# Kernel optimization log

Measured on AMD Instinct MI355X. Metric: run time of the kernel, lower is better.

The kernel has to match this reference:

```python
"""Hybrid YOCO-style decoder trunk: stick-breaking self-attention layers, then sliding-window GQA layers with attention sinks that share one K/V.

Inputs:  x (BATCH, SEQ, D_MODEL) float32 plus learned parameters (see setup_inputs).
Output:  (BATCH, SEQ, D_MODEL) float32.

Layers 0..N_A-1 : x += StickBreakingAttn(RMSNorm(x)); x += SqReLU-MLP(RMSNorm(x))
shared K/V      : K, V = RMSNorm(x) @ W_kv + b_kv, from the stream after the last A layer (incl. its MLP)
Layers N_A..    : x += SWA-GQA-with-sinks(RMSNorm(x); shared K, V; T5 relative bias); x += SqReLU-MLP(RMSNorm(x))
final RMSNorm.
"""
import math
import jax, jax.numpy as jnp
from jax import lax

D_MODEL = 1024
BATCH = 8
SEQ = 4096
DEPTH = 4

N_A_LAYERS = DEPTH // 2
N_B_LAYERS = DEPTH - N_A_LAYERS

HEAD_DIM = 64
SB_HEADS = D_MODEL // HEAD_DIM
SWA_Q_HEADS = D_MODEL // HEAD_DIM
SWA_KV_HEADS = SWA_Q_HEADS // 8
SWA_GROUP = SWA_Q_HEADS // SWA_KV_HEADS
WINDOW = 128
BLOCK = 128
D_FF = 4 * D_MODEL
NUM_BUCKETS = 32
MAX_EXACT = NUM_BUCKETS // 2
MAX_DISTANCE = 128
EPS = 1e-5
NEG_INF = -1e30


def rmsnorm(x, g):
    xf = x.astype(jnp.float32)
    y = xf * lax.rsqrt(jnp.mean(xf * xf, axis=-1, keepdims=True) + EPS)
    return (y * g.astype(jnp.float32)).astype(x.dtype)


def sq_relu_mlp(x, w_up, w_down):
    u = jax.nn.relu(x @ w_up)
    return (u * u) @ w_down


def stick_breaking_attention(x, w_qkv, w_o):
    """A[t,s] = beta_ts * prod_{s<j<t}(1-beta_tj), beta = sigmoid(q.k/sqrt(d)), s < t only; o_t = sum_s A[t,s] v_s."""
    b, s_len, _ = x.shape
    nb = s_len // BLOCK
    scale = 1.0 / math.sqrt(HEAD_DIM)
    q, k, v = jnp.split(x @ w_qkv, 3, axis=-1)
    q = q.reshape(b, nb, BLOCK, SB_HEADS, HEAD_DIM).transpose(1, 0, 3, 2, 4)
    k = k.reshape(b, s_len, SB_HEADS, HEAD_DIM).transpose(0, 2, 1, 3)
    v = v.reshape(b, s_len, SB_HEADS, HEAD_DIM).transpose(0, 2, 1, 3)
    key_pos = jnp.arange(s_len)

    def one_block(args):
        q_blk, blk = args
        z = jnp.einsum('bhqd,bhkd->bhqk', q_blk, k, preferred_element_type=jnp.float32) * scale
        q_pos = blk * BLOCK + jnp.arange(BLOCK)
        causal = key_pos[None, :] < q_pos[:, None]
        log_1m = jnp.where(causal, jax.nn.log_sigmoid(-z), 0.0)
        after = lax.cumsum(log_1m, axis=3, reverse=True) - log_1m
        w = jnp.where(causal, jnp.exp(jax.nn.log_sigmoid(z) + after), 0.0)
        return jnp.einsum('bhqk,bhkd->bhqd', w.astype(v.dtype), v)

    o = lax.map(one_block, (q, jnp.arange(nb)))
    o = o.transpose(1, 0, 3, 2, 4).reshape(b, s_len, SB_HEADS * HEAD_DIM)
    return o @ w_o


def t5_bucket(n):
    """Causal T5 bucketing of distance n = t - s >= 0 into NUM_BUCKETS log-spaced buckets."""
    nf = jnp.maximum(n, 1).astype(jnp.float32)
    large = MAX_EXACT + (jnp.log(nf / MAX_EXACT) / math.log(MAX_DISTANCE / MAX_EXACT)
                         * (NUM_BUCKETS - MAX_EXACT)).astype(jnp.int32)
    large = jnp.minimum(large, NUM_BUCKETS - 1)
    return jnp.where(n < MAX_EXACT, n, large)


def band_distance():
    qi = jnp.arange(BLOCK)[:, None]
    kj = jnp.arange(2 * BLOCK)[None, :]
    return qi + BLOCK - kj


def relative_bias_band(rel_bias):
    bucket = t5_bucket(jnp.maximum(band_distance(), 0))
    bias = rel_bias.astype(jnp.float32)[bucket]
    return bias.transpose(2, 0, 1).reshape(SWA_KV_HEADS, SWA_GROUP, BLOCK, 2 * BLOCK)


def band_valid(nb):
    dist = band_distance()
    key_pos = jnp.arange(nb)[:, None, None] * BLOCK - BLOCK + jnp.arange(2 * BLOCK)[None, None, :]
    return (dist >= 0) & (dist < WINDOW) & (key_pos >= 0)


def to_band(t):
    """(B,S,G,dh) -> (B,nb,2*BLOCK,G,dh): keys of previous and current block for each query block."""
    b, s_len, g, dh = t.shape
    nb = s_len // BLOCK
    prev = jnp.pad(t, ((0, 0), (BLOCK, 0), (0, 0), (0, 0)))[:, :s_len].reshape(b, nb, BLOCK, g, dh)
    cur = t.reshape(b, nb, BLOCK, g, dh)
    return jnp.concatenate([prev, cur], axis=2)


def shared_kv(h, kv_norm, w_kv, b_kv):
    b, s_len, _ = h.shape
    kv = rmsnorm(h, kv_norm) @ w_kv + b_kv
    k, v = jnp.split(kv, 2, axis=-1)
    k = k.reshape(b, s_len, SWA_KV_HEADS, HEAD_DIM)
    v = v.reshape(b, s_len, SWA_KV_HEADS, HEAD_DIM)
    return to_band(k), to_band(v)


def swa_sink_attention(x, k_band, v_band, w_q, b_q, sinks, w_o, b_o, bias_band, valid):
    """Sliding-window GQA; softmax over window keys plus one learned sink logit per head."""
    b, s_len, _ = x.shape
    nb = s_len // BLOCK
    scale = 1.0 / math.sqrt(HEAD_DIM)
    q = (x @ w_q + b_q).reshape(b, nb, BLOCK, SWA_KV_HEADS, SWA_GROUP, HEAD_DIM)
    s = jnp.einsum('bnqgrd,bnkgd->bngrqk', q, k_band, preferred_element_type=jnp.float32) * scale
    s = s + bias_band[None, None]
    s = jnp.where(valid[None, :, None, None], s, NEG_INF)
    sink = jnp.broadcast_to(sinks.astype(jnp.float32).reshape(SWA_KV_HEADS, SWA_GROUP, 1, 1),
                            s.shape[:-1] + (1,))
    p = jax.nn.softmax(jnp.concatenate([s, sink], axis=-1), axis=-1)[..., :-1]
    o = jnp.einsum('bngrqk,bnkgd->bnqgrd', p.astype(v_band.dtype), v_band)
    return o.reshape(b, s_len, SWA_Q_HEADS * HEAD_DIM) @ w_o + b_o


def setup_inputs(seed: int = 0) -> dict:
    key = jax.random.key(seed)
    ks = jax.random.split(key, 20)
    f32 = jnp.float32

    def nrm(k, shape, fan_in):
        return jax.random.normal(k, shape, f32) * fan_in ** -0.5

    def gain(k, shape):
        return 1.0 + 0.02 * jax.random.normal(k, shape, f32)

    kv_width = 2 * SWA_KV_HEADS * HEAD_DIM
    return {
        "x": jax.random.normal(ks[0], (BATCH, SEQ, D_MODEL), f32),
        "a_norm": gain(ks[1], (N_A_LAYERS, D_MODEL)),
        "a_wqkv": nrm(ks[2], (N_A_LAYERS, D_MODEL, 3 * SB_HEADS * HEAD_DIM), D_MODEL),
        "a_wo": nrm(ks[3], (N_A_LAYERS, SB_HEADS * HEAD_DIM, D_MODEL), SB_HEADS * HEAD_DIM),
        "kv_norm": gain(ks[4], (D_MODEL,)),
        "w_kv": nrm(ks[5], (D_MODEL, kv_width), D_MODEL),
        "b_kv": 0.02 * jax.random.normal(ks[6], (kv_width,), f32),
        "b_norm": gain(ks[7], (N_B_LAYERS, D_MODEL)),
        "b_wq": nrm(ks[8], (N_B_LAYERS, D_MODEL, SWA_Q_HEADS * HEAD_DIM), D_MODEL),
        "b_bq": 0.02 * jax.random.normal(ks[9], (N_B_LAYERS, SWA_Q_HEADS * HEAD_DIM), f32),
        "b_sinks": 0.5 * jax.random.normal(ks[10], (N_B_LAYERS, SWA_Q_HEADS), f32),
        "b_wo": nrm(ks[11], (N_B_LAYERS, SWA_Q_HEADS * HEAD_DIM, D_MODEL), SWA_Q_HEADS * HEAD_DIM),
        "b_bo": 0.02 * jax.random.normal(ks[12], (N_B_LAYERS, D_MODEL), f32),
        "rel_bias": 0.5 * jax.random.normal(ks[13], (NUM_BUCKETS, SWA_Q_HEADS), f32),
        "mlp_norm": gain(ks[14], (DEPTH, D_MODEL)),
        "mlp_up": nrm(ks[15], (DEPTH, D_MODEL, D_FF), D_MODEL),
        "mlp_down": nrm(ks[16], (DEPTH, D_FF, D_MODEL), D_FF),
        "final_norm": gain(ks[17], (D_MODEL,)),
    }


def reference(x, a_norm, a_wqkv, a_wo, kv_norm, w_kv, b_kv, b_norm, b_wq, b_bq, b_sinks,
              b_wo, b_bo, rel_bias, mlp_norm, mlp_up, mlp_down, final_norm):
    nb = x.shape[1] // BLOCK
    bias_band = relative_bias_band(rel_bias)
    valid = band_valid(nb)
    h = x
    k_band = v_band = None
    for layer in range(DEPTH):
        if layer < N_A_LAYERS:
            h = h + stick_breaking_attention(rmsnorm(h, a_norm[layer]), a_wqkv[layer], a_wo[layer])
        else:
            j = layer - N_A_LAYERS
            if j == 0:
                k_band, v_band = shared_kv(h, kv_norm, w_kv, b_kv)
            h = h + swa_sink_attention(rmsnorm(h, b_norm[j]), k_band, v_band, b_wq[j], b_bq[j],
                                       b_sinks[j], b_wo[j], b_bo[j], bias_band, valid)
        h = h + sq_relu_mlp(rmsnorm(h, mlp_norm[layer]), mlp_up[layer], mlp_down[layer])
    return rmsnorm(h, final_norm)
```

## Files before the change

kernel.hip:

```cpp
#include <hip/hip_runtime.h>
#include <hip/hip_cooperative_groups.h>
#include <cstdio>
#include <cstdint>
namespace cg = cooperative_groups;
namespace pg8 {
#define PG8_LAS __attribute__((address_space(3)))
typedef unsigned short bf16_t;
typedef short bf16x8 __attribute__((ext_vector_type(8)));
typedef float f32x4 __attribute__((ext_vector_type(4)));
typedef unsigned u32x4 __attribute__((ext_vector_type(4)));
constexpr int BM = 256, BK = 64, HALF = 128, HTB = HALF * BK * 2  , STAGE_BYTES = 8 * HTB, NXCD = 8, WGM = 8;

__host__ __device__ __forceinline__ int lds_byte(int r, int c) { const int st = (r >> 4) * 2 + (c >> 5), rr = r & 15, cc = c & 31, ob = rr * 64 + cc * 2; return st * 1024 + (ob ^ (((ob >> 9) & 1) << 5)); }
__host__ __device__ __forceinline__ void stage_rc(int b, int& R, int& C) { const int st = b / 1024, sb = b % 1024, swz = sb ^ (((sb >> 9) & 1) << 5); R = (st >> 1) * 16 + swz / 64; C = (st & 1) * 32 + (swz % 64) / 2; }
__host__ __device__ __forceinline__ int perm32(int rho) { const int n = rho >> 4, i = rho & 15; return 8 * (i >> 2) + 4 * n + (i & 3); }

struct Unit { int pm, pn; };
struct Gemm { const bf16_t* A; const bf16_t* Bt; int M, N, K; };

struct StaticOrder {
    int nM, nN, nwg, G, c;
    __host__ __device__ void init(int M, int N, int G_, int c_) { nM = M / BM; nN = N / BM; nwg = nM * nN; G = G_; c = c_; }
    __host__ __device__ bool next(int i, Unit& u) const {
        const long L = (long)i * G + c; if (L >= nwg) return false;
        int wgid = (int)L; { const int q = nwg / NXCD, r = nwg % NXCD, xcd = wgid % NXCD, off = wgid / NXCD; wgid = (xcd < r ? xcd * (q + 1) : r * (q + 1) + (xcd - r) * q) + off; }
        const int nig = WGM * nN, gid = wgid / nig, fm = gid * WGM, gsz = (nM - fm) < WGM ? (nM - fm) : WGM;
        u.pm = fm + ((wgid % nig) % gsz); u.pn = (wgid % nig) / gsz; return true;
    }
    __device__ __forceinline__ void a_ready(const Unit&) const {}
    __device__ __forceinline__ void done(const Unit&) const {}
};

__device__ __forceinline__ unsigned cvt_pk_bf16(float lo, float hi) { unsigned r; asm volatile("v_cvt_pk_bf16_f32 %0, %1, %2" : "=v"(r) : "v"(lo), "v"(hi)); return r; }
typedef float f32x2 __attribute__((ext_vector_type(2)));
typedef unsigned u32x2 __attribute__((ext_vector_type(2)));
constexpr float RMS_EPS = 1e-5f;
constexpr int DM = 1024, SEQ = 4096, FF = 4096;
__device__ __forceinline__ float rstd_of(float ssq) { return 1.0f / sqrtf(ssq * (1.0f / 1024.0f) + RMS_EPS); }
__device__ __forceinline__ unsigned short bf1(float v) { return (unsigned short)(cvt_pk_bf16(v, 0.f) & 0xffffu); }

struct EpiQKV {
    static constexpr bool PERM = true, AFTER_DRAIN = false;
    bf16_t* Q; bf16_t* K; bf16_t* VT; const float* ssq;
    __device__ __forceinline__ void operator()(const f32x4 (&acc)[2][2][4][2], const Unit& u, int wr, int wc, int fr, int fq) const {
        const int row0 = u.pm * BM + wr * 64 + fr;
        const int t = u.pn >> 2, col0 = (u.pn & 3) * BM + wc * 32 + 8 * fq;
        if (t < 2) {
            bf16_t* base = t == 0 ? Q : K;
#pragma unroll
            for (int ai = 0; ai < 2; ++ai)
#pragma unroll
                for (int m = 0; m < 4; ++m) { const int row = row0 + ai * HALF + m * 16; const float rs = rstd_of(ssq[row]); bf16_t* rowp = base + (size_t)row * DM + col0;
#pragma unroll
                    for (int bj = 0; bj < 2; ++bj) { const f32x4 v0 = acc[ai][bj][m][0] * rs, v1 = acc[ai][bj][m][1] * rs; u32x4 w;
                        w.x = cvt_pk_bf16(v0[0], v0[1]); w.y = cvt_pk_bf16(v0[2], v0[3]); w.z = cvt_pk_bf16(v1[0], v1[1]); w.w = cvt_pk_bf16(v1[2], v1[3]);
                        *(u32x4*)(rowp + bj * HALF) = w; } }
        } else {
#pragma unroll
            for (int ai = 0; ai < 2; ++ai)
#pragma unroll
                for (int m = 0; m < 4; ++m) { asm volatile("" ::: "memory"); const int row = row0 + ai * HALF + m * 16; const float rs = rstd_of(ssq[row]); const int b = row >> 12, s = row & 4095;
                    bf16_t* cp = VT + ((size_t)(b * DM + col0)) * SEQ + s;
#pragma unroll
                    for (int bj = 0; bj < 2; ++bj)
#pragma unroll
                        for (int n = 0; n < 2; ++n)
#pragma unroll
                            for (int j = 0; j < 4; ++j) cp[(size_t)(bj * HALF + 4 * n + j) * SEQ] = bf1(acc[ai][bj][m][n][j] * rs); }
        }
    }
};

template <bool HAS_KV> struct EpiQB {
    static constexpr bool PERM = true, AFTER_DRAIN = false;
    bf16_t* Q; bf16_t* Ksh; bf16_t* VTsh; const float* bq; const float* bkv; const float* ssq;
    __device__ __forceinline__ void operator()(const f32x4 (&acc)[2][2][4][2], const Unit& u, int wr, int wc, int fr, int fq) const {
        const int row0 = u.pm * BM + wr * 64 + fr;
        if (!HAS_KV || u.pn < 4) {
            const int col0 = u.pn * BM + wc * 32 + 8 * fq;
#pragma unroll
            for (int ai = 0; ai < 2; ++ai)
#pragma unroll
                for (int m = 0; m < 4; ++m) { const int row = row0 + ai * HALF + m * 16; const float rs = rstd_of(ssq[row]); bf16_t* rowp = Q + (size_t)row * DM + col0;
#pragma unroll
                    for (int bj = 0; bj < 2; ++bj) { const f32x4 b0 = *(const f32x4*)(bq + col0 + bj * HALF), b1 = *(const f32x4*)(bq + col0 + bj * HALF + 4);
                        const f32x4 v0 = acc[ai][bj][m][0] * rs + b0, v1 = acc[ai][bj][m][1] * rs + b1; u32x4 w;
                        w.x = cvt_pk_bf16(v0[0], v0[1]); w.y = cvt_pk_bf16(v0[2], v0[3]); w.z = cvt_pk_bf16(v1[0], v1[1]); w.w = cvt_pk_bf16(v1[2], v1[3]);
                        *(u32x4*)(rowp + bj * HALF) = w; }
                    asm volatile("" ::: "memory"); }
        } else {
            const int c0 = wc * 32 + 8 * fq;
#pragma unroll
            for (int ai = 0; ai < 2; ++ai)
#pragma unroll
                for (int m = 0; m < 4; ++m) { const int row = row0 + ai * HALF + m * 16; const float rs = rstd_of(ssq[row]); const int b = row >> 12, s = row & 4095;
                    { const f32x4 b0 = *(const f32x4*)(bkv + c0), b1 = *(const f32x4*)(bkv + c0 + 4);
                      const f32x4 v0 = acc[ai][0][m][0] * rs + b0, v1 = acc[ai][0][m][1] * rs + b1; u32x4 w;
                      w.x = cvt_pk_bf16(v0[0], v0[1]); w.y = cvt_pk_bf16(v0[2], v0[3]); w.z = cvt_pk_bf16(v1[0], v1[1]); w.w = cvt_pk_bf16(v1[2], v1[3]);
                      *(u32x4*)(Ksh + (size_t)row * 128 + c0) = w; }
                    bf16_t* cp = VTsh + ((size_t)(b * 128 + c0)) * SEQ + s;
#pragma unroll
                    for (int n = 0; n < 2; ++n) { const f32x4 bb = *(const f32x4*)(bkv + 128 + c0 + 4 * n);
#pragma unroll
                        for (int j = 0; j < 4; ++j) cp[(size_t)(4 * n + j) * SEQ] = bf1(acc[ai][1][m][n][j] * rs + bb[j]); }
                    asm volatile("" ::: "memory"); }
        }
    }
};

struct EpiUp {
    static constexpr bool PERM = true, AFTER_DRAIN = false;
    bf16_t* U; const float* ssq;
    __device__ __forceinline__ void operator()(const f32x4 (&acc)[2][2][4][2], const Unit& u, int wr, int wc, int fr, int fq) const {
        const int row0 = u.pm * BM + wr * 64 + fr, col0 = u.pn * BM + wc * 32 + 8 * fq;
#pragma unroll
        for (int ai = 0; ai < 2; ++ai)
#pragma unroll
            for (int m = 0; m < 4; ++m) { const int row = row0 + ai * HALF + m * 16; const float rs = rstd_of(ssq[row]); bf16_t* rowp = U + (size_t)row * FF + col0;
#pragma unroll
                for (int bj = 0; bj < 2; ++bj) { f32x4 v0 = acc[ai][bj][m][0] * rs, v1 = acc[ai][bj][m][1] * rs;
#pragma unroll
                    for (int j = 0; j < 4; ++j) { const float a = fmaxf(v0[j], 0.f), b = fmaxf(v1[j], 0.f); v0[j] = a * a; v1[j] = b * b; }
                    u32x4 w; w.x = cvt_pk_bf16(v0[0], v0[1]); w.y = cvt_pk_bf16(v0[2], v0[3]); w.z = cvt_pk_bf16(v1[0], v1[1]); w.w = cvt_pk_bf16(v1[2], v1[3]);
                    *(u32x4*)(rowp + bj * HALF) = w; } }
    }
};

struct EpiResid {
    static constexpr bool PERM = false, AFTER_DRAIN = false;
    const float* base; float* out; bf16_t* hb; const float* bias; float* ssq_out;
    __device__ __forceinline__ void operator()(const f32x4 (&acc)[2][2][4][2], const Unit& u, int wr, int wc, int fr, int fq) const {
        const int row0 = u.pm * BM + wr * 64 + fr, col0 = u.pn * BM + wc * 32 + 4 * fq;
        f32x4 bv[2][2];
#pragma unroll
        for (int bj = 0; bj < 2; ++bj)
#pragma unroll
            for (int n = 0; n < 2; ++n) bv[bj][n] = bias ? *(const f32x4*)(bias + col0 + bj * HALF + n * 16) : (f32x4){0.f, 0.f, 0.f, 0.f};
#pragma unroll
        for (int ai = 0; ai < 2; ++ai)
#pragma unroll
            for (int m = 0; m < 4; ++m) { const int row = row0 + ai * HALF + m * 16; const size_t off = (size_t)row * DM + col0; float s = 0.f;
#pragma unroll
                for (int bj = 0; bj < 2; ++bj)
#pragma unroll
                    for (int n = 0; n < 2; ++n) { const f32x4 bs = *(const f32x4*)(base + off + bj * HALF + n * 16); const f32x4 v = bs + acc[ai][bj][m][n] + bv[bj][n];
                        *(f32x4*)(out + off + bj * HALF + n * 16) = v; u32x2 w; w.x = cvt_pk_bf16(v[0], v[1]); w.y = cvt_pk_bf16(v[2], v[3]);
                        *(u32x2*)(hb + off + bj * HALF + n * 16) = w; s += (v[0] * v[0] + v[1] * v[1]) + (v[2] * v[2] + v[3] * v[3]); }
                s += __shfl_xor(s, 16); s += __shfl_xor(s, 32);
                if (fq == 0) atomicAdd(ssq_out + row, s);
                asm volatile("" ::: "memory"); }
    }
};

template <class Epi, class Sched, bool ALIGN_EPI = false, bool SP2 = false>
__device__ __forceinline__ void gemm_phase(PG8_LAS unsigned char* lds, const Gemm g, const Sched& S, const Epi& E) {
    int tid_l = threadIdx.x; asm volatile("" : "+v"(tid_l));
    const int tid = tid_l, wid = __builtin_amdgcn_readfirstlane(tid >> 6), lane = tid & 63, wr = wid >> 2, wc = wid & 3, fr = lane & 15, fq = lane >> 4;
    const int K = g.K, nt = K / BK;
    unsigned voffA[2], voffB[2];
#pragma unroll
    for (int i = 0; i < 2; ++i) { int R, C; stage_rc(tid * 16 + i * 8192, R, C); const int Rb = Epi::PERM ? ((R & ~31) + perm32(R & 31)) : R;
        voffA[i] = (unsigned)(R * K + C) * 2u; voffB[i] = (unsigned)(Rb * K + C) * 2u; }
    const size_t kstep = (size_t)(BK * 2);
    const size_t hstep = (size_t)HALF * K * 2;
    const size_t tstep = 2 * hstep;
    const unsigned ldsw = (unsigned)wid * 1024u;
    const int aoff = lds_byte(wr * 64 + fr, fq * 8), boff = lds_byte(wc * 32 + fr, fq * 8);
#define PG8_SA(b, h) (((b) * 2 + (h)) * HTB)
#define PG8_SB(b, h) ((4 + (b) * 2 + (h)) * HTB)
#define PG8_STAGE(bufoff, gbase, voff) do { _Pragma("unroll") for (int _i = 0; _i < 2; ++_i) \
        __builtin_amdgcn_global_load_lds((const unsigned*)((const char*)(gbase) + (voff)[_i]), (PG8_LAS unsigned*)(lds + (bufoff) + ldsw + _i * 8192), 16, 0, 0); } while (0)
#define PG8_LDA(dst, b, h) do { _Pragma("unroll") for (int m = 0; m < 4; ++m) _Pragma("unroll") for (int k = 0; k < 2; ++k) dst[m][k] = *(const PG8_LAS bf16x8*)(lds + PG8_SA(b, h) + aoff + m * 2048 + k * 1024); } while (0)
#define PG8_LDB(dst, b, h) do { _Pragma("unroll") for (int n = 0; n < 2; ++n) _Pragma("unroll") for (int k = 0; k < 2; ++k) dst[n][k] = *(const PG8_LAS bf16x8*)(lds + PG8_SB(b, h) + boff + n * 2048 + k * 1024); } while (0)
#define PG8_MMA(ai, bj, At, Bt) do { __builtin_amdgcn_s_setprio(1); _Pragma("unroll") for (int m = 0; m < 4; ++m) _Pragma("unroll") for (int n = 0; n < 2; ++n) _Pragma("unroll") for (int k = 0; k < 2; ++k) \
        acc[ai][bj][m][n] = __builtin_amdgcn_mfma_f32_16x16x32_bf16(Bt[n][k], At[m][k], acc[ai][bj][m][n], 0, 0, 0); __builtin_amdgcn_s_setprio(0); } while (0)
#define PG8_WAIT_V(n) asm volatile("s_waitcnt vmcnt(" #n ")" ::: "memory")
#define PG8_WAIT_L(n) asm volatile("s_waitcnt lgkmcnt(" #n ")" ::: "memory")
#define PG8_BAR __builtin_amdgcn_s_barrier()
#define PG8_SCHED __builtin_amdgcn_sched_barrier(0)
    Unit cur, nxt; int ui = 0;
    if (!S.next(0, cur)) return;
    f32x4 acc[2][2][4][2];
#pragma unroll
    for (int a = 0; a < 2; ++a)
#pragma unroll
        for (int b = 0; b < 2; ++b)
#pragma unroll
            for (int m = 0; m < 4; ++m)
#pragma unroll
                for (int n = 0; n < 2; ++n) acc[a][b][m][n] = (f32x4){0.f, 0.f, 0.f, 0.f};
    bf16x8 At[4][2], B0[2][2], B1[2][2];
    const char* cA = (const char*)g.A + (size_t)cur.pm * tstep; const char* cB = (const char*)g.Bt + (size_t)cur.pn * tstep;
    S.a_ready(cur);
    if constexpr (SP2) {
        PG8_STAGE(PG8_SB(0, 0), cB, voffB); PG8_STAGE(PG8_SB(0, 1), cB + hstep, voffB); PG8_STAGE(PG8_SA(0, 0), cA, voffA); PG8_STAGE(PG8_SA(0, 1), cA + hstep, voffA);
        if (wr == 1) PG8_BAR;
        PG8_WAIT_V(2); PG8_BAR;
        PG8_STAGE(PG8_SB(1, 0), cB + kstep, voffB); PG8_STAGE(PG8_SA(1, 0), cA + kstep, voffA); PG8_STAGE(PG8_SB(1, 1), cB + hstep + kstep, voffB);
        PG8_WAIT_V(6); PG8_BAR;
    } else {
        PG8_STAGE(PG8_SB(0, 0), cB, voffB); PG8_STAGE(PG8_SA(0, 0), cA, voffA); PG8_STAGE(PG8_SB(0, 1), cB + hstep, voffB); PG8_STAGE(PG8_SA(0, 1), cA + hstep, voffA);
        if (wr == 1) PG8_BAR;
        PG8_WAIT_V(4); PG8_BAR;
        PG8_STAGE(PG8_SB(1, 0), cB + kstep, voffB); PG8_STAGE(PG8_SA(1, 0), cA + kstep, voffA); PG8_STAGE(PG8_SB(1, 1), cB + hstep + kstep, voffB);
        PG8_WAIT_V(6); PG8_BAR;
    }
    for (;;) {
        const bool has_next = S.next(ui + 1, nxt);
        const char* nA = has_next ? (const char*)g.A + (size_t)nxt.pm * tstep : cA; const char* nB = has_next ? (const char*)g.Bt + (size_t)nxt.pn * tstep : cB;
        for (int t = 0; t < nt; t += 2) {
            const bool last = (t == nt - 2);
            const char* a1 = cA + (size_t)(t + 1) * kstep;
            const char* a2 = last ? nA : cA + (size_t)(t + 2) * kstep; const char* b2 = last ? nB : cB + (size_t)(t + 2) * kstep;
            const char* a3 = a2 + kstep; const char* b3 = b2 + kstep;
            if (last && has_next) S.a_ready(nxt);
            if constexpr (SP2) {
            PG8_LDB(B0, 0, 0); PG8_LDB(B1, 0, 1); PG8_SCHED; PG8_LDA(At, 0, 0); PG8_STAGE(PG8_SA(1, 1), a1 + hstep, voffA);
            PG8_WAIT_V(8); PG8_WAIT_L(0); PG8_BAR; PG8_MMA(0, 0, At, B0); PG8_MMA(0, 1, At, B1); PG8_BAR; PG8_SCHED;
            PG8_LDA(At, 0, 1); PG8_STAGE(PG8_SB(0, 0), b2, voffB); PG8_STAGE(PG8_SB(0, 1), b2 + hstep, voffB); PG8_STAGE(PG8_SA(0, 0), a2, voffA);
            PG8_WAIT_V(8); PG8_WAIT_L(0); PG8_BAR; PG8_MMA(1, 0, At, B0); PG8_MMA(1, 1, At, B1); PG8_BAR; PG8_SCHED;
            PG8_LDB(B0, 1, 0); PG8_LDB(B1, 1, 1); PG8_SCHED; PG8_LDA(At, 1, 0); PG8_STAGE(PG8_SA(0, 1), a2 + hstep, voffA);
            PG8_WAIT_V(8); PG8_WAIT_L(0); PG8_BAR; PG8_MMA(0, 0, At, B0); PG8_MMA(0, 1, At, B1); PG8_BAR; PG8_SCHED;
            PG8_LDA(At, 1, 1); PG8_STAGE(PG8_SB(1, 0), b3, voffB); PG8_STAGE(PG8_SB(1, 1), b3 + hstep, voffB); PG8_STAGE(PG8_SA(1, 0), a3, voffA);
            PG8_WAIT_V(8); PG8_WAIT_L(0); PG8_BAR; PG8_MMA(1, 0, At, B0); PG8_MMA(1, 1, At, B1); PG8_BAR; PG8_SCHED;
            } else {
            PG8_LDB(B0, 0, 0); PG8_SCHED; PG8_LDA(At, 0, 0); PG8_STAGE(PG8_SA(1, 1), a1 + hstep, voffA);
            PG8_WAIT_L(8); PG8_BAR; PG8_WAIT_L(0); PG8_MMA(0, 0, At, B0); PG8_BAR; PG8_SCHED;
            PG8_LDB(B1, 0, 1); PG8_STAGE(PG8_SB(0, 0), b2, voffB);
            PG8_BAR; PG8_WAIT_L(0); PG8_MMA(0, 1, At, B1); PG8_BAR;
            PG8_LDA(At, 0, 1); PG8_STAGE(PG8_SA(0, 0), a2, voffA);
            PG8_BAR; PG8_WAIT_L(0); PG8_MMA(1, 0, At, B0); PG8_BAR; PG8_SCHED;
            PG8_STAGE(PG8_SB(0, 1), b2 + hstep, voffB);
            PG8_WAIT_V(6); PG8_BAR; PG8_MMA(1, 1, At, B1); PG8_BAR;
            PG8_LDB(B0, 1, 0); PG8_SCHED; PG8_LDA(At, 1, 0); PG8_STAGE(PG8_SA(0, 1), a2 + hstep, voffA);
            PG8_WAIT_L(8); PG8_BAR; PG8_WAIT_L(0); PG8_MMA(0, 0, At, B0); PG8_BAR; PG8_SCHED;
            PG8_LDB(B1, 1, 1); PG8_STAGE(PG8_SB(1, 0), b3, voffB);
            PG8_BAR; PG8_WAIT_L(0); PG8_MMA(0, 1, At, B1); PG8_BAR;
            PG8_LDA(At, 1, 1); PG8_STAGE(PG8_SA(1, 0), a3, voffA);
            PG8_BAR; PG8_WAIT_L(0); PG8_MMA(1, 0, At, B0); PG8_BAR; PG8_SCHED;
            PG8_STAGE(PG8_SB(1, 1), b3 + hstep, voffB);
            PG8_WAIT_V(6); PG8_BAR; PG8_MMA(1, 1, At, B1); PG8_BAR;
            }
        }
        if constexpr (ALIGN_EPI) { if (wr == 0) PG8_BAR; }
        if constexpr (!Epi::AFTER_DRAIN) { E(acc, cur, wr, wc, fr, fq); S.done(cur); }
        if (!has_next) break;
#pragma unroll
        for (int a = 0; a < 2; ++a)
#pragma unroll
            for (int b = 0; b < 2; ++b)
#pragma unroll
                for (int m = 0; m < 4; ++m)
#pragma unroll
                    for (int n = 0; n < 2; ++n) acc[a][b][m][n] = (f32x4){0.f, 0.f, 0.f, 0.f};
        cur = nxt; cA = nA; cB = nB; ++ui;
        if constexpr (ALIGN_EPI) { if (wr == 1) PG8_BAR; }
    }
    PG8_WAIT_V(0);
    if constexpr (!ALIGN_EPI) { if (wr == 0) PG8_BAR; }
    PG8_BAR;
    if constexpr (Epi::AFTER_DRAIN) { E.fused(acc, cur, wr, wc, fr, fq, lds, wid, lane); S.done(cur); }
#undef PG8_SA
#undef PG8_SB
#undef PG8_STAGE
#undef PG8_LDA
#undef PG8_LDB
#undef PG8_MMA
#undef PG8_WAIT_V
#undef PG8_WAIT_L
#undef PG8_BAR
#undef PG8_SCHED
}
}

#define LAS __attribute__((address_space(3)))
typedef unsigned short bf16;
typedef unsigned v4u __attribute__((ext_vector_type(4)));
typedef unsigned v2u __attribute__((ext_vector_type(2)));
typedef float f32x4 __attribute__((ext_vector_type(4)));
typedef float f32x16 __attribute__((ext_vector_type(16)));
typedef short bf16x8 __attribute__((ext_vector_type(8)));
using pg8::cvt_pk_bf16;

constexpr int NWAVES = 8;
constexpr int BATCH = 8, SEQ = 4096, D = 1024, FF = 4096, M = BATCH * SEQ;
constexpr size_t MiB = 1u << 20;
constexpr size_t WS_SSQ = 0;
constexpr size_t WS_BAR = 1280 * 1024;
constexpr size_t WS_TAB = 1536 * 1024;
constexpr size_t WS_WA_QKV = 2 * MiB, WS_WA_O = 8 * MiB, WA_STRIDE = 8 * MiB;
constexpr size_t WS_WB_Q0 = 18 * MiB;
constexpr size_t WS_WB_Q1 = 21 * MiB;
constexpr size_t WS_WB_O = 23 * MiB;
constexpr size_t WS_WUP = 27 * MiB, WS_WDN = 35 * MiB, WM_STRIDE = 16 * MiB;
constexpr size_t WS_HB = 92 * MiB;
constexpr size_t WS_KSH = 156 * MiB, WS_VTSH = 164 * MiB;
constexpr size_t WS_BIG = 172 * MiB;
constexpr size_t WS_END = 428 * MiB;
constexpr int LDS_BYTES = 147456;

__device__ __forceinline__ float wave_sum(float v) {
#pragma unroll
    for (int o = 1; o < 64; o <<= 1) v += __shfl_xor(v, o);
    return v;
}
typedef float f32x2_t __attribute__((ext_vector_type(2))); typedef __bf16 bf16x2_t __attribute__((ext_vector_type(2)));
__device__ __forceinline__ unsigned pk2(float lo, float hi) { f32x2_t v = {lo, hi}; bf16x2_t b = __builtin_convertvector(v, bf16x2_t); return __builtin_bit_cast(unsigned, b); }

__device__ __forceinline__ void transpose_item(const float* W, const float* gain, int K, int N, bf16* WT, int row_off, LAS float* scr, int item, int lane) {
    const int nblk = N / 32, kb = item / nblk, nb = item % nblk, k0 = 64 * kb, n0 = 32 * nb;
    const float* wp = W + (size_t)(k0 + (lane >> 5)) * N + n0 + (lane & 31);
    float v[32];
#pragma unroll
    for (int i = 0; i < 32; ++i) v[i] = wp[(size_t)(2 * i) * N];
    const int c = lane & 7;
    f32x4 g0 = {1.f, 1.f, 1.f, 1.f}, g1 = {1.f, 1.f, 1.f, 1.f};
    if (gain) { g0 = *(const f32x4*)(gain + k0 + 8 * c); g1 = *(const f32x4*)(gain + k0 + 8 * c + 4); }
#pragma unroll
    for (int i = 0; i < 32; ++i) scr[(2 * i + (lane >> 5)) * 33 + (lane & 31)] = v[i];
    asm volatile("s_waitcnt lgkmcnt(0)" ::: "memory");
#pragma unroll
    for (int j = 0; j < 4; ++j) { const int n = (lane >> 3) + 8 * j; const LAS float* s = scr + (8 * c) * 33 + n;
        v4u o; o.x = pk2(s[0 * 33] * g0.x, s[1 * 33] * g0.y); o.y = pk2(s[2 * 33] * g0.z, s[3 * 33] * g0.w); o.z = pk2(s[4 * 33] * g1.x, s[5 * 33] * g1.y); o.w = pk2(s[6 * 33] * g1.z, s[7 * 33] * g1.w);
        *(v4u*)(WT + (size_t)(row_off + n0 + n) * K + k0 + 8 * c) = o; }
    asm volatile("s_waitcnt lgkmcnt(0)" ::: "memory");
}

__device__ __forceinline__ int pi32(int m) { return (m & ~12) | ((m & 4) << 1) | ((m & 8) >> 1); }
#define MFMA32(a, b, c) __builtin_amdgcn_mfma_f32_32x32x16_bf16((a), (b), (c), 0, 0, 0)
constexpr float LOG2E = 1.4426950408889634f, LN2 = 0.6931471805599453f;

__device__ __forceinline__ void sb_attn_phase(const bf16* Q, const bf16* K, const bf16* VT, bf16* O, int gw, int ngw, int lane_in) {
    int lane = lane_in; asm volatile("" : "+v"(lane));
    const int ql = lane & 31, hi = lane >> 5, kperm = pi32(ql);
    for (int unit = gw; unit < BATCH * 16 * (SEQ / 32); unit += ngw) {
        const int qt = unit & 127, bh = unit >> 7, h = bh & 15, b = bh >> 4, q0 = qt * 32, t = q0 + ql;
        const size_t tok0 = (size_t)b * SEQ;
        const bf16* qp = Q + (tok0 + q0 + ql) * D + h * 64 + 8 * hi;
        bf16x8 qf[4];
#pragma unroll
        for (int kk = 0; kk < 4; ++kk) qf[kk] = *(const bf16x8*)(qp + 16 * kk);
        f32x16 o0, o1;
#pragma unroll
        for (int r = 0; r < 16; ++r) { o0[r] = 0.f; o1[r] = 0.f; }
        float carry = 0.f;
        const bf16* kbase = K + tok0 * D + h * 64 + 8 * hi;
        const bf16* vbase = VT + ((size_t)(b * D + h * 64 + ql)) * SEQ + 8 * hi;
        for (int jb = q0 >> 6; jb >= 0; --jb) {
            const int k0 = jb * 64;
            bf16x8 kf[2][4], vf[2][4];
#pragma unroll
            for (int hf = 0; hf < 2; ++hf)
#pragma unroll
                for (int kk = 0; kk < 4; ++kk) kf[hf][kk] = *(const bf16x8*)(kbase + (size_t)(k0 + 32 * hf + kperm) * D + 16 * kk);
#pragma unroll
            for (int dh = 0; dh < 2; ++dh)
#pragma unroll
                for (int c = 0; c < 4; ++c) vf[dh][c] = *(const bf16x8*)(vbase + (size_t)(32 * dh) * SEQ + k0 + 16 * c);
            f32x16 p0, p1;
#pragma unroll
            for (int r = 0; r < 16; ++r) { p0[r] = 0.f; p1[r] = 0.f; }
#pragma unroll
            for (int kk = 0; kk < 4; ++kk) { p0 = MFMA32(kf[0][kk], qf[kk], p0); p1 = MFMA32(kf[1][kk], qf[kk], p1); }
            float L[4][8], ls[4][8], cs[4], pcs[4];
#pragma unroll
            for (int c = 0; c < 4; ++c) { float acc = 0.f;
#pragma unroll
                for (int i = 0; i < 8; ++i) {
                    const float z = ((c < 2) ? p0[8 * (c & 1) + i] : p1[8 * (c & 1) + i]) * 0.125f;
                    const bool valid = (k0 + 16 * c + 8 * hi + i) < t;
                    const float e = __builtin_amdgcn_exp2f(-fabsf(z) * LOG2E);
                    const float sp = __builtin_amdgcn_logf(1.0f + e) * LN2;
                    L[c][i] = valid ? -(fmaxf(z, 0.f) + sp) : 0.f;
                    ls[c][i] = valid ? (fminf(z, 0.f) - sp) : -1e30f;
                    acc += L[c][i]; }
                cs[c] = acc; }
#pragma unroll
            for (int c = 0; c < 4; ++c) pcs[c] = __shfl_xor(cs[c], 32);
            float run = carry;
            bf16x8 wf[4];
#pragma unroll
            for (int c = 3; c >= 0; --c) {
                float r_ = run + (hi == 0 ? pcs[c] : 0.f);
                float w[8];
#pragma unroll
                for (int i = 7; i >= 0; --i) { w[i] = __builtin_amdgcn_exp2f((ls[c][i] + r_) * LOG2E); r_ += L[c][i]; }
                v4u pk; pk.x = pk2(w[0], w[1]); pk.y = pk2(w[2], w[3]); pk.z = pk2(w[4], w[5]); pk.w = pk2(w[6], w[7]);
                wf[c] = __builtin_bit_cast(bf16x8, pk);
                run += cs[c] + pcs[c]; }
            carry = run;
#pragma unroll
            for (int c = 0; c < 4; ++c) { o0 = MFMA32(vf[0][c], wf[c], o0); o1 = MFMA32(vf[1][c], wf[c], o1); }
            if (__all(carry < -104.0f)) break;
        }
        bf16* op = O + (tok0 + q0 + ql) * D + h * 64 + 4 * hi;
#pragma unroll
        for (int g = 0; g < 4; ++g) {
            v2u a; a.x = pk2(o0[4 * g], o0[4 * g + 1]); a.y = pk2(o0[4 * g + 2], o0[4 * g + 3]); *(v2u*)(op + 8 * g) = a;
            v2u c; c.x = pk2(o1[4 * g], o1[4 * g + 1]); c.y = pk2(o1[4 * g + 2], o1[4 * g + 3]); *(v2u*)(op + 32 + 8 * g) = c; }
    }
}

__device__ __forceinline__ void swa_attn_phase(const bf16* Q, const bf16* Ksh, const bf16* VTsh, bf16* O, const float* sinks, const LAS float* tab, int gw, int ngw, int lane_in) {
    int lane = lane_in; asm volatile("" : "+v"(lane));
    const int ql = lane & 31, hi = lane >> 5, kperm = pi32(ql);
    for (int unit = gw; unit < BATCH * 16 * (SEQ / 32); unit += ngw) {
        const int qt = unit & 127, bh = unit >> 7, qh = bh & 15, b = bh >> 4, kvh = qh >> 3, q0 = qt * 32, t = q0 + ql;
        const size_t tok0 = (size_t)b * SEQ;
        const bf16* qp = Q + (tok0 + q0 + ql) * D + qh * 64 + 8 * hi;
        bf16x8 qf[4];
#pragma unroll
        for (int kk = 0; kk < 4; ++kk) qf[kk] = *(const bf16x8*)(qp + 16 * kk);
        const float sink = sinks[qh];
        const LAS float* tb = tab + qh * 128;
        bf16x8 kf[5][4], vf[5][2][2];
        const bf16* vbase = VTsh + ((size_t)(b * 128 + kvh * 64 + ql)) * SEQ + 8 * hi;
#pragma unroll
        for (int j = 0; j < 5; ++j) {
            const int k0 = q0 - 128 + 32 * j;
            if (k0 >= 0) {
                const bf16* kp = Ksh + (tok0 + k0 + kperm) * 128 + kvh * 64 + 8 * hi;
#pragma unroll
                for (int kk = 0; kk < 4; ++kk) kf[j][kk] = *(const bf16x8*)(kp + 16 * kk);
            } else {
#pragma unroll
                for (int kk = 0; kk < 4; ++kk) kf[j][kk] = (bf16x8){0, 0, 0, 0, 0, 0, 0, 0};
            }
        }
        f32x16 p[5];
        float mx = sink;
#pragma unroll
        for (int j = 0; j < 5; ++j) {
#pragma unroll
            for (int r = 0; r < 16; ++r) p[j][r] = 0.f;
#pragma unroll
            for (int kk = 0; kk < 4; ++kk) p[j] = MFMA32(kf[j][kk], qf[kk], p[j]);
        }
        __builtin_amdgcn_sched_barrier(0);
#pragma unroll
        for (int j = 0; j < 5; ++j) {
            const int k0 = q0 - 128 + 32 * j;
            if (k0 >= 0) {
#pragma unroll
                for (int a = 0; a < 2; ++a) { vf[j][a][0] = *(const bf16x8*)(vbase + k0 + 16 * a); vf[j][a][1] = *(const bf16x8*)(vbase + (size_t)32 * SEQ + k0 + 16 * a); }
            } else {
#pragma unroll
                for (int a = 0; a < 2; ++a) { vf[j][a][0] = (bf16x8){0, 0, 0, 0, 0, 0, 0, 0}; vf[j][a][1] = (bf16x8){0, 0, 0, 0, 0, 0, 0, 0}; }
            }
        }
#pragma unroll
        for (int j = 0; j < 5; ++j) {
            const int k0 = q0 - 128 + 32 * j;
#pragma unroll
            for (int r = 0; r < 16; ++r) {
                const int dist = t - (k0 + 16 * (r >> 3) + 8 * hi + (r & 7));
                const bool valid = (k0 >= 0) && dist >= 0 && dist < 128;
                const float s = valid ? (p[j][r] * 0.125f + tb[dist & 127]) : -1e30f;
                p[j][r] = s; mx = fmaxf(mx, s); }
        }
        mx = fmaxf(mx, __shfl_xor(mx, 32));
        float sum = 0.f;
        bf16x8 pf[5][2];
#pragma unroll
        for (int j = 0; j < 5; ++j) {
            float e[16];
#pragma unroll
            for (int r = 0; r < 16; ++r) { e[r] = __builtin_amdgcn_exp2f((p[j][r] - mx) * LOG2E); sum += e[r]; }
#pragma unroll
            for (int a = 0; a < 2; ++a) { v4u pk; pk.x = pk2(e[8 * a], e[8 * a + 1]); pk.y = pk2(e[8 * a + 2], e[8 * a + 3]); pk.z = pk2(e[8 * a + 4], e[8 * a + 5]); pk.w = pk2(e[8 * a + 6], e[8 * a + 7]);
                pf[j][a] = __builtin_bit_cast(bf16x8, pk); }
        }
        sum += __shfl_xor(sum, 32);
        sum += __builtin_amdgcn_exp2f((sink - mx) * LOG2E);
        const float inv = 1.0f / sum;
        f32x16 o0, o1;
#pragma unroll
        for (int r = 0; r < 16; ++r) { o0[r] = 0.f; o1[r] = 0.f; }
#pragma unroll
        for (int j = 0; j < 5; ++j)
#pragma unroll
            for (int a = 0; a < 2; ++a) { o0 = MFMA32(vf[j][a][0], pf[j][a], o0); o1 = MFMA32(vf[j][a][1], pf[j][a], o1); }
        bf16* op = O + (tok0 + q0 + ql) * D + qh * 64 + 4 * hi;
#pragma unroll
        for (int g = 0; g < 4; ++g) {
            v2u a; a.x = pk2(o0[4 * g] * inv, o0[4 * g + 1] * inv); a.y = pk2(o0[4 * g + 2] * inv, o0[4 * g + 3] * inv); *(v2u*)(op + 8 * g) = a;
            v2u c; c.x = pk2(o1[4 * g] * inv, o1[4 * g + 1] * inv); c.y = pk2(o1[4 * g + 2] * inv, o1[4 * g + 3] * inv); *(v2u*)(op + 32 + 8 * g) = c; }
    }
}


__device__ __forceinline__ float bf2f(bf16 v) { return __uint_as_float((unsigned)v << 16); }
__device__ __forceinline__ void sb_attn_naive(const bf16* Q, const bf16* K, const bf16* VT, bf16* O, int gtid_in, int gthreads) {
    int gtid = gtid_in; asm volatile("" : "+v"(gtid));
    for (int idx = gtid; idx < BATCH * 16 * SEQ; idx += gthreads) {
        const int t = idx & 4095, bh = idx >> 12, h = bh & 15, b = bh >> 4;
        const size_t tok0 = (size_t)b * SEQ;
        float o[64]; const bf16* q = Q + (tok0 + t) * D + h * 64;
#pragma unroll
        for (int d = 0; d < 64; ++d) o[d] = 0.f;
        float carry = 0.f;
        for (int s = t - 1; s >= 0; --s) {
            float z = 0.f;
#pragma unroll
            for (int d = 0; d < 64; ++d) z += bf2f(q[d]) * bf2f(K[(tok0 + s) * D + h * 64 + d]);
            z *= 0.125f;
            const float sp = __builtin_amdgcn_logf(1.0f + __builtin_amdgcn_exp2f(-fabsf(z) * 1.4426950408889634f)) * 0.6931471805599453f;
            const float w = __builtin_amdgcn_exp2f((fminf(z, 0.f) - sp + carry) * 1.4426950408889634f);
            carry += -(fmaxf(z, 0.f) + sp);
#pragma unroll
            for (int d = 0; d < 64; ++d) o[d] += w * bf2f(VT[((size_t)(b * D + h * 64 + d)) * SEQ + s]);
            if (carry < -104.f) break;
        }
#pragma unroll
        for (int d = 0; d < 64; ++d) O[(tok0 + t) * D + h * 64 + d] = pg8::bf1(o[d]);
    }
}
__device__ __forceinline__ void swa_attn_naive(const bf16* Q, const bf16* Ksh, const bf16* VTsh, bf16* O, const float* sinks, const float* tabg, int gtid_in, int gthreads) {
    int gtid = gtid_in; asm volatile("" : "+v"(gtid));
    for (int idx = gtid; idx < BATCH * 16 * SEQ; idx += gthreads) {
        const int t = idx & 4095, bh = idx >> 12, qh = bh & 15, b = bh >> 4, kvh = qh >> 3;
        const size_t tok0 = (size_t)b * SEQ;
        float o[64]; const bf16* q = Q + (tok0 + t) * D + qh * 64;
#pragma unroll
        for (int d = 0; d < 64; ++d) o[d] = 0.f;
        const float sink = sinks[qh];
        float mx = sink, sum = 0.f;
        const int s_lo = t - 127 > 0 ? t - 127 : 0;
        for (int s = s_lo; s <= t; ++s) {
            float z = 0.f;
#pragma unroll
            for (int d = 0; d < 64; ++d) z += bf2f(q[d]) * bf2f(Ksh[(tok0 + s) * 128 + kvh * 64 + d]);
            z = z * 0.125f + tabg[qh * 128 + (t - s)];
            const float nm = fmaxf(mx, z), sc = __builtin_amdgcn_exp2f((mx - nm) * 1.4426950408889634f), e = __builtin_amdgcn_exp2f((z - nm) * 1.4426950408889634f);
            sum = sum * sc + e; mx = nm;
#pragma unroll
            for (int d = 0; d < 64; ++d) o[d] = o[d] * sc + e * bf2f(VTsh[((size_t)(b * 128 + kvh * 64 + d)) * SEQ + s]);
        }
        sum += __builtin_amdgcn_exp2f((sink - mx) * 1.4426950408889634f);
        const float inv = 1.0f / sum;
#pragma unroll
        for (int d = 0; d < 64; ++d) O[(tok0 + t) * D + qh * 64 + d] = pg8::bf1(o[d] * inv);
    }
}
#define XB_TMO      128
#define XB_XCNT(j)  (256  + 64 * (j))
#define XB_XSUB(j)  (1280 + 64 * (j))
#define XB_XGEN(j)  (2304 + 64 * (j))
#define XB_TOP      3328
#define XB_TOPGEN   3392
#define XCD_BAR_WORDS 3456
#define XB_SPIN_CAP (1u << 18)

__device__ __forceinline__ unsigned xb_ld(unsigned* p)              { return __hip_atomic_load(p, __ATOMIC_RELAXED, __HIP_MEMORY_SCOPE_AGENT); }
__device__ __forceinline__ unsigned xb_add(unsigned* p, unsigned v) { return __hip_atomic_fetch_add(p, v, __ATOMIC_RELAXED, __HIP_MEMORY_SCOPE_AGENT); }
__device__ __forceinline__ unsigned xb_xcc_id() { return (unsigned)__builtin_amdgcn_s_getreg((3 << 11) | 20) & 0xFu; }
#define XB_SPIN(cond, bar) do { unsigned _sp = 0; while (cond) { __builtin_amdgcn_s_sleep(1); \
    if ((++_sp & 255u) == 0u) { if (xb_ld(&(bar)[XB_TMO])) break; if (_sp > XB_SPIN_CAP) { atomicAdd(&(bar)[XB_TMO], 1u); break; } } } } while (0)

struct XcdBarrier {
    unsigned* bar; unsigned x;
    volatile LAS unsigned* st;
};

__device__ __forceinline__ XcdBarrier xcd_barrier_post(unsigned* bar, volatile LAS unsigned* st) {
    XcdBarrier b; b.bar = bar; b.x = xb_xcc_id(); b.st = st;
    if (threadIdx.x == 0) (void)xb_add(&bar[XB_XCNT(b.x)], 1u);
    return b;
}
__device__ __forceinline__ void xcd_barrier_complete(unsigned* bar, unsigned x, unsigned& nloc, unsigned& nx) {
    const unsigned G = gridDim.x * gridDim.y * gridDim.z;
    unsigned sum, cnt, mine, sp = 0u;
    for (;;) {
        sum = 0u; cnt = 0u; mine = 0u;
#pragma unroll
        for (unsigned j = 0; j < 16; ++j) { const unsigned c = xb_ld(&bar[XB_XCNT(j)]); sum += c; cnt += (c > 0u) ? 1u : 0u; mine = (j == x) ? c : mine; }
        if (sum == G) break;
        __builtin_amdgcn_s_sleep(1);
        if ((++sp & 255u) == 0u) { if (xb_ld(&bar[XB_TMO])) break; if (sp > XB_SPIN_CAP) { atomicAdd(&bar[XB_TMO], 1u); break; } }
    }
    nloc = mine > 0u ? mine : 1u; nx = cnt > 0u ? cnt : 1u;
}

__device__ __forceinline__ void xcd_barrier(const XcdBarrier& b) {
    asm volatile("s_waitcnt vmcnt(0)" ::: "memory");
    __syncthreads();
    if (threadIdx.x == 0) {
        unsigned* bar = b.bar;
        __builtin_amdgcn_s_waitcnt(0);
        unsigned nloc = b.st[0], nx = b.st[1];
        if (nloc == 0u) { xcd_barrier_complete(bar, b.x, nloc, nx); b.st[0] = nloc; b.st[1] = nx; }
        const unsigned old = xb_add(&bar[XB_XSUB(b.x)], 1u);
        const unsigned gen = old / nloc;
        if (old + 1u == (gen + 1u) * nloc) {
            __builtin_amdgcn_fence(__ATOMIC_RELEASE, "agent");
            asm volatile("s_waitcnt vmcnt(0)" ::: "memory");
            const unsigned og = xb_add(&bar[XB_TOP], 1u);
            const unsigned tg = og / nx;
// ... 233 lines not shown
```

Baseline: 4.180 ms.

## Retile K/V into head-major blocked layouts and software-pipeline stick-breaking key blocks

The QKV and shared-KV epilogues now write K head-major as (batch, head, seq, 64) and V^T as tiles of 32 tokens by 64 dims per head, so each key/value block that attention reads is contiguous. The stick-breaking loop now walks 32-key blocks instead of 64 and prefetches the next block's K/V fragments into registers while computing the current one. It also folds the LOG2E scaling into the scores up front to drop per-element multiplies. This targets strided global loads and load latency in attention, at the cost of more loop iterations, extra live registers, and scattered 2-byte V^T stores in the epilogue.

```diff
diff --git a/kernel.hip b/kernel.hip
--- a/kernel.hip
+++ b/kernel.hip
@@ -46,27 +46,28 @@
         const int row0 = u.pm * BM + wr * 64 + fr;
         const int t = u.pn >> 2, col0 = (u.pn & 3) * BM + wc * 32 + 8 * fq;
         if (t < 2) {
-            bf16_t* base = t == 0 ? Q : K;
 #pragma unroll
             for (int ai = 0; ai < 2; ++ai)
 #pragma unroll
-                for (int m = 0; m < 4; ++m) { const int row = row0 + ai * HALF + m * 16; const float rs = rstd_of(ssq[row]); bf16_t* rowp = base + (size_t)row * DM + col0;
+                for (int m = 0; m < 4; ++m) { const int row = row0 + ai * HALF + m * 16; const float rs = rstd_of(ssq[row]);
+                    bf16_t* rowp = t == 0 ? Q + (size_t)row * DM + col0 : K + ((size_t)((row >> 12) * 16 + (col0 >> 6)) * SEQ + (row & 4095)) * 64 + (col0 & 63);
+                    const size_t bjstep = t == 0 ? (size_t)HALF : (size_t)2 * SEQ * 64;
 #pragma unroll
                     for (int bj = 0; bj < 2; ++bj) { const f32x4 v0 = acc[ai][bj][m][0] * rs, v1 = acc[ai][bj][m][1] * rs; u32x4 w;
                         w.x = cvt_pk_bf16(v0[0], v0[1]); w.y = cvt_pk_bf16(v0[2], v0[3]); w.z = cvt_pk_bf16(v1[0], v1[1]); w.w = cvt_pk_bf16(v1[2], v1[3]);
-                        *(u32x4*)(rowp + bj * HALF) = w; } }
+                        *(u32x4*)(rowp + bj * bjstep) = w; } }
         } else {
 #pragma unroll
             for (int ai = 0; ai < 2; ++ai)
 #pragma unroll
                 for (int m = 0; m < 4; ++m) { asm volatile("" ::: "memory"); const int row = row0 + ai * HALF + m * 16; const float rs = rstd_of(ssq[row]); const int b = row >> 12, s = row & 4095;
-                    bf16_t* cp = VT + ((size_t)(b * DM + col0)) * SEQ + s;
+                    bf16_t* cp = VT + ((((size_t)(b * 16 + (col0 >> 6))) * 128 + (s >> 5)) * 64 + (col0 & 63)) * 32 + (s & 31);
 #pragma unroll
                     for (int bj = 0; bj < 2; ++bj)
 #pragma unroll
                         for (int n = 0; n < 2; ++n)
 #pragma unroll
-                            for (int j = 0; j < 4; ++j) cp[(size_t)(bj * HALF + 4 * n + j) * SEQ] = bf1(acc[ai][bj][m][n][j] * rs); }
+                            for (int j = 0; j < 4; ++j) cp[(size_t)bj * (2 * 128 * 64 * 32) + (4 * n + j) * 32] = bf1(acc[ai][bj][m][n][j] * rs); }
         }
     }
 };
@@ -97,12 +98,12 @@
                     { const f32x4 b0 = *(const f32x4*)(bkv + c0), b1 = *(const f32x4*)(bkv + c0 + 4);
                       const f32x4 v0 = acc[ai][0][m][0] * rs + b0, v1 = acc[ai][0][m][1] * rs + b1; u32x4 w;
                       w.x = cvt_pk_bf16(v0[0], v0[1]); w.y = cvt_pk_bf16(v0[2], v0[3]); w.z = cvt_pk_bf16(v1[0], v1[1]); w.w = cvt_pk_bf16(v1[2], v1[3]);
-                      *(u32x4*)(Ksh + (size_t)row * 128 + c0) = w; }
-                    bf16_t* cp = VTsh + ((size_t)(b * 128 + c0)) * SEQ + s;
+                      *(u32x4*)(Ksh + ((size_t)(b * 2 + (c0 >> 6)) * SEQ + s) * 64 + (c0 & 63)) = w; }
+                    bf16_t* cp = VTsh + ((((size_t)(b * 2 + (c0 >> 6))) * 128 + (s >> 5)) * 64 + (c0 & 63)) * 32 + (s & 31);
 #pragma unroll
                     for (int n = 0; n < 2; ++n) { const f32x4 bb = *(const f32x4*)(bkv + 128 + c0 + 4 * n);
 #pragma unroll
-                        for (int j = 0; j < 4; ++j) cp[(size_t)(4 * n + j) * SEQ] = bf1(acc[ai][1][m][n][j] * rs + bb[j]); }
+                        for (int j = 0; j < 4; ++j) cp[(4 * n + j) * 32] = bf1(acc[ai][1][m][n][j] * rs + bb[j]); }
                     asm volatile("" ::: "memory"); }
         }
     }
@@ -344,54 +345,67 @@
 #pragma unroll
         for (int r = 0; r < 16; ++r) { o0[r] = 0.f; o1[r] = 0.f; }
         float carry = 0.f;
-        const bf16* kbase = K + tok0 * D + h * 64 + 8 * hi;
-        const bf16* vbase = VT + ((size_t)(b * D + h * 64 + ql)) * SEQ + 8 * hi;
-        for (int jb = q0 >> 6; jb >= 0; --jb) {
-            const int k0 = jb * 64;
-            bf16x8 kf[2][4], vf[2][4];
-#pragma unroll
-            for (int hf = 0; hf < 2; ++hf)
-#pragma unroll
-                for (int kk = 0; kk < 4; ++kk) kf[hf][kk] = *(const bf16x8*)(kbase + (size_t)(k0 + 32 * hf + kperm) * D + 16 * kk);
+        const bf16* kbase = K + ((size_t)(b * 16 + h) * SEQ + kperm) * 64 + 8 * hi;
+        const bf16* vbase = VT + (((size_t)(b * 16 + h) * 128) * 64 + ql) * 32 + 8 * hi;
+        bf16x8 kf[4], vf[2][2], kn[4], vn[2][2];
+        { const int k0 = q0;
+#pragma unroll
+          for (int kk = 0; kk < 4; ++kk) kf[kk] = *(const bf16x8*)(kbase + (size_t)k0 * 64 + 16 * kk);
+#pragma unroll
+          for (int dh = 0; dh < 2; ++dh)
+#pragma unroll
+              for (int a = 0; a < 2; ++a) vf[dh][a] = *(const bf16x8*)(vbase + (size_t)k0 * 64 + (32 * dh) * 32 + 16 * a); }
+        for (int jb = qt; jb >= 0; --jb) {
+            const int k0 = jb * 32;
+            if (jb > 0) {
+                const int k1 = k0 - 32;
+#pragma unroll
+                for (int kk = 0; kk < 4; ++kk) kn[kk] = *(const bf16x8*)(kbase + (size_t)k1 * 64 + 16 * kk);
+#pragma unroll
+                for (int dh = 0; dh < 2; ++dh)
+#pragma unroll
+                    for (int a = 0; a < 2; ++a) vn[dh][a] = *(const bf16x8*)(vbase + (size_t)k1 * 64 + (32 * dh) * 32 + 16 * a);
+            }
+            f32x16 p;
+#pragma unroll
+            for (int r = 0; r < 16; ++r) p[r] = 0.f;
+#pragma unroll
+            for (int kk = 0; kk < 4; ++kk) p = MFMA32(kf[kk], qf[kk], p);
+            float L[2][8], ls[2][8], cs[2], pcs[2];
+#pragma unroll
+            for (int a = 0; a < 2; ++a) { float acc = 0.f;
+#pragma unroll
+                for (int i = 0; i < 8; ++i) {
+                    const float z = p[8 * a + i] * (0.125f * LOG2E);
+                    const bool valid = (k0 + 16 * a + 8 * hi + i) < t;
+                    const float sp = __builtin_amdgcn_logf(1.0f + __builtin_amdgcn_exp2f(-fabsf(z)));
+                    L[a][i] = valid ? -(fmaxf(z, 0.f) + sp) : 0.f;
+                    ls[a][i] = valid ? (fminf(z, 0.f) - sp) : -1e30f;
+                    acc += L[a][i]; }
+                cs[a] = acc; }
+#pragma unroll
+            for (int a = 0; a < 2; ++a) pcs[a] = __shfl_xor(cs[a], 32);
+            float run = carry;
+            bf16x8 wf[2];
+#pragma unroll
+            for (int a = 1; a >= 0; --a) {
+                float r_ = run + (hi == 0 ? pcs[a] : 0.f);
+                float w[8];
+#pragma unroll
+                for (int i = 7; i >= 0; --i) { w[i] = __builtin_amdgcn_exp2f(ls[a][i] + r_); r_ += L[a][i]; }
+                v4u pk; pk.x = pk2(w[0], w[1]); pk.y = pk2(w[2], w[3]); pk.z = pk2(w[4], w[5]); pk.w = pk2(w[6], w[7]);
+                wf[a] = __builtin_bit_cast(bf16x8, pk);
+                run += cs[a] + pcs[a]; }
+            carry = run;
+#pragma unroll
+            for (int a = 0; a < 2; ++a) { o0 = MFMA32(vf[0][a], wf[a], o0); o1 = MFMA32(vf[1][a], wf[a], o1); }
+            if (__all(carry < -104.0f * LOG2E)) break;
+#pragma unroll
+            for (int kk = 0; kk < 4; ++kk) kf[kk] = kn[kk];
 #pragma unroll
             for (int dh = 0; dh < 2; ++dh)
 #pragma unroll
-                for (int c = 0; c < 4; ++c) vf[dh][c] = *(const bf16x8*)(vbase + (size_t)(32 * dh) * SEQ + k0 + 16 * c);
-            f32x16 p0, p1;
-#pragma unroll
-            for (int r = 0; r < 16; ++r) { p0[r] = 0.f; p1[r] = 0.f; }
-#pragma unroll
-            for (int kk = 0; kk < 4; ++kk) { p0 = MFMA32(kf[0][kk], qf[kk], p0); p1 = MFMA32(kf[1][kk], qf[kk], p1); }
-            float L[4][8], ls[4][8], cs[4], pcs[4];
-#pragma unroll
-            for (int c = 0; c < 4; ++c) { float acc = 0.f;
-#pragma unroll
-                for (int i = 0; i < 8; ++i) {
-                    const float z = ((c < 2) ? p0[8 * (c & 1) + i] : p1[8 * (c & 1) + i]) * 0.125f;
-                    const bool valid = (k0 + 16 * c + 8 * hi + i) < t;
-                    const float e = __builtin_amdgcn_exp2f(-fabsf(z) * LOG2E);
-                    const float sp = __builtin_amdgcn_logf(1.0f + e) * LN2;
-                    L[c][i] = valid ? -(fmaxf(z, 0.f) + sp) : 0.f;
-                    ls[c][i] = valid ? (fminf(z, 0.f) - sp) : -1e30f;
-                    acc += L[c][i]; }
-                cs[c] = acc; }
-#pragma unroll
-            for (int c = 0; c < 4; ++c) pcs[c] = __shfl_xor(cs[c], 32);
-            float run = carry;
-            bf16x8 wf[4];
-#pragma unroll
-            for (int c = 3; c >= 0; --c) {
-                float r_ = run + (hi == 0 ? pcs[c] : 0.f);
-                float w[8];
-#pragma unroll
-                for (int i = 7; i >= 0; --i) { w[i] = __builtin_amdgcn_exp2f((ls[c][i] + r_) * LOG2E); r_ += L[c][i]; }
-                v4u pk; pk.x = pk2(w[0], w[1]); pk.y = pk2(w[2], w[3]); pk.z = pk2(w[4], w[5]); pk.w = pk2(w[6], w[7]);
-                wf[c] = __builtin_bit_cast(bf16x8, pk);
-                run += cs[c] + pcs[c]; }
-            carry = run;
-#pragma unroll
-            for (int c = 0; c < 4; ++c) { o0 = MFMA32(vf[0][c], wf[c], o0); o1 = MFMA32(vf[1][c], wf[c], o1); }
-            if (__all(carry < -104.0f)) break;
+                for (int a = 0; a < 2; ++a) vf[dh][a] = vn[dh][a];
         }
         bf16* op = O + (tok0 + q0 + ql) * D + h * 64 + 4 * hi;
 #pragma unroll
@@ -414,12 +428,12 @@
         const float sink = sinks[qh];
         const LAS float* tb = tab + qh * 128;
         bf16x8 kf[5][4], vf[5][2][2];
-        const bf16* vbase = VTsh + ((size_t)(b * 128 + kvh * 64 + ql)) * SEQ + 8 * hi;
+        const bf16* vbase = VTsh + (((size_t)(b * 2 + kvh) * 128) * 64 + ql) * 32 + 8 * hi;
 #pragma unroll
         for (int j = 0; j < 5; ++j) {
             const int k0 = q0 - 128 + 32 * j;
             if (k0 >= 0) {
-                const bf16* kp = Ksh + (tok0 + k0 + kperm) * 128 + kvh * 64 + 8 * hi;
+                const bf16* kp = Ksh + ((size_t)(b * 2 + kvh) * SEQ + k0 + kperm) * 64 + 8 * hi;
 #pragma unroll
                 for (int kk = 0; kk < 4; ++kk) kf[j][kk] = *(const bf16x8*)(kp + 16 * kk);
             } else {
@@ -442,7 +456,7 @@
             const int k0 = q0 - 128 + 32 * j;
             if (k0 >= 0) {
 #pragma unroll
-                for (int a = 0; a < 2; ++a) { vf[j][a][0] = *(const bf16x8*)(vbase + k0 + 16 * a); vf[j][a][1] = *(const bf16x8*)(vbase + (size_t)32 * SEQ + k0 + 16 * a); }
+                for (int a = 0; a < 2; ++a) { vf[j][a][0] = *(const bf16x8*)(vbase + (size_t)k0 * 64 + 16 * a); vf[j][a][1] = *(const bf16x8*)(vbase + (size_t)k0 * 64 + 32 * 32 + 16 * a); }
             } else {
 #pragma unroll
                 for (int a = 0; a < 2; ++a) { vf[j][a][0] = (bf16x8){0, 0, 0, 0, 0, 0, 0, 0}; vf[j][a][1] = (bf16x8){0, 0, 0, 0, 0, 0, 0, 0}; }
```

Measured after the change: 4.086 ms. 1.02x faster.
